# Kernel tuning notes

Hardware: AMD Instinct MI355X
Metric: run time of the kernel (lower is better)

## Reference

```python
import math
import jax
import jax.numpy as jnp
from jax import lax
import numpy as np

D_MODEL = 2048
BATCH = 1
SEQ = 8192
DEPTH = 4

N_MEM = 256
Q_BLOCK = 128
RMS_EPS = 1e-6
NEG_INF = -1e30
MAX_POS_OFFSET = 1024

S5_WIDTH = 1024
S5_GROUP = 16
S5_GROUPS = S5_WIDTH // S5_GROUP
S5_STATE = 64
S5_DT_MIN = 1e-3
S5_DT_MAX = 1e-1

FOX_HEADS = 8
FOX_HEAD_DIM = 128
FOX_WIDTH = FOX_HEADS * FOX_HEAD_DIM
FOX_FORGET_BIAS = 2.0

MEM_HEADS = 4
MEM_HEAD_DIM = 128
MEM_WIDTH = MEM_HEADS * MEM_HEAD_DIM

MLA_HEADS = 8
MLA_Q_RANK = 512
MLA_KV_RANK = 512
MLA_NOPE = 128
MLA_ROPE = 64
MLA_V = 128
MLA_WIDTH = MLA_HEADS * MLA_V
ROPE_THETA = 10000.0

NSA_HEADS = 8
NSA_KV_GROUPS = 2
NSA_HEAD_DIM = 128
NSA_WIDTH = NSA_HEADS * NSA_HEAD_DIM
NSA_KV = NSA_KV_GROUPS * NSA_HEAD_DIM
NSA_CMP_LEN = 32
NSA_CMP_STRIDE = 16
NSA_CMP_HIDDEN = 256
NSA_SLC_BLOCK = 64
NSA_SLC_TOPK = 16
NSA_WINDOW = 512
FORCE_SCORE = 1e6

T5_BUCKETS = 32
T5_MAX_DIST = 1024

N_EVEN = (DEPTH + 1) // 2
N_ODD = DEPTH // 2
EVEN_SPLITS = (S5_WIDTH, S5_WIDTH, FOX_WIDTH, FOX_WIDTH, FOX_WIDTH, FOX_HEADS, FOX_WIDTH, MEM_WIDTH, MEM_WIDTH)
ODD_SPLITS = (MLA_Q_RANK, MLA_KV_RANK, MLA_ROPE, MLA_WIDTH, NSA_WIDTH, NSA_KV, NSA_KV, NSA_KV, NSA_KV, NSA_KV, NSA_KV, 3 * NSA_HEADS, NSA_WIDTH, MEM_WIDTH, MEM_WIDTH)
EVEN_IN = sum(EVEN_SPLITS)
ODD_IN = sum(ODD_SPLITS)
MIX_WIDTH = S5_WIDTH + FOX_WIDTH + MEM_WIDTH


def rms_norm(x, g):
    xf = x.astype(jnp.float32)
    y = xf * lax.rsqrt(jnp.mean(xf * xf, axis=-1, keepdims=True) + RMS_EPS)
    return (y * g.astype(jnp.float32)).astype(x.dtype)


def split_cols(h, sizes):
    return jnp.split(h, np.cumsum(sizes)[:-1].tolist(), axis=-1)


def rope(x, positions):
    half = x.shape[-1] // 2
    inv_freq = ROPE_THETA ** (-jnp.arange(half, dtype=jnp.float32) / half)
    ang = positions.astype(jnp.float32)[..., None] * inv_freq
    cos = jnp.cos(ang)[:, :, None, :]
    sin = jnp.sin(ang)[:, :, None, :]
    x1 = x[..., :half].astype(jnp.float32)
    x2 = x[..., half:].astype(jnp.float32)
    return jnp.concatenate([x1 * cos - x2 * sin, x1 * sin + x2 * cos], axis=-1).astype(x.dtype)


def t5_bucket(dist):
    n = jnp.maximum(dist, 0)
    max_exact = T5_BUCKETS // 2
    log_ratio = jnp.log(jnp.maximum(n, 1).astype(jnp.float32) / max_exact) / math.log(T5_MAX_DIST / max_exact)
    large = jnp.minimum(max_exact + (log_ratio * (T5_BUCKETS - max_exact)).astype(jnp.int32), T5_BUCKETS - 1)
    return jnp.where(n < max_exact, n, large)


def causal_block_attention(q, k, v, scale, log_decay=None):
    B_, L, H, _ = q.shape
    nblk = L // Q_BLOCK
    k_idx = jnp.arange(L)
    qb = q.reshape(B_, nblk, Q_BLOCK, H, -1).swapaxes(0, 1)
    cb = None if log_decay is None else log_decay.reshape(B_, nblk, Q_BLOCK, H).swapaxes(0, 1)
    ck = None if log_decay is None else log_decay.transpose(0, 2, 1)[:, :, None, :]

    def one_block(args):
        qi, ci, blk = args
        s = jnp.einsum('bqhd,bkhd->bhqk', qi, k, preferred_element_type=jnp.float32) * scale
        if ci is not None:
            s = s + ci.transpose(0, 2, 1)[..., None] - ck
        t = blk * Q_BLOCK + jnp.arange(Q_BLOCK)
        s = jnp.where(k_idx[None, :] <= t[:, None], s, NEG_INF)
        p = jax.nn.softmax(s, axis=-1)
        return jnp.einsum('bhqk,bkhd->bqhd', p.astype(v.dtype), v)

    o = lax.map(one_block, (qb, cb, jnp.arange(nblk)))
    return o.swapaxes(0, 1).reshape(B_, L, H, v.shape[-1])


def memory_attention(q, mem_kv):
    B_, L, _ = q.shape
    M = mem_kv.shape[1]
    qh = q.reshape(B_, L, MEM_HEADS, MEM_HEAD_DIM)
    km, vm = jnp.split(mem_kv, 2, axis=-1)
    km = km.reshape(B_, M, MEM_HEADS, MEM_HEAD_DIM)
    vm = vm.reshape(B_, M, MEM_HEADS, MEM_HEAD_DIM)
    s = jnp.einsum('blhd,bmhd->bhlm', qh, km, preferred_element_type=jnp.float32) * MEM_HEAD_DIM ** -0.5
    p = jax.nn.softmax(s, axis=-1)
    return jnp.einsum('bhlm,bmhd->blhd', p.astype(vm.dtype), vm).reshape(B_, L, MEM_WIDTH)


def s5_mixer(u, lam_re, lam_im, log_dt, b_re, b_im, c_re, c_im, d_skip, w_glu):
    f32 = jnp.float32
    B_, L, _ = u.shape
    uf = u.astype(f32).reshape(B_, L, S5_GROUPS, S5_GROUP)
    dt = jnp.exp(log_dt.astype(f32))[:, None]
    lr = lam_re.astype(f32)
    li = lam_im.astype(f32)
    mag = jnp.exp(lr * dt)
    ab_re = mag * jnp.cos(li * dt)
    ab_im = mag * jnp.sin(li * dt)
    den = lr * lr + li * li
    nr = ab_re - 1.0
    f_re = (nr * lr + ab_im * li) / den
    f_im = (ab_im * lr - nr * li) / den
    br = b_re.astype(f32)
    bim = b_im.astype(f32)
    bb_re = f_re[..., None] * br - f_im[..., None] * bim
    bb_im = f_re[..., None] * bim + f_im[..., None] * br
    bu_re = jnp.einsum('gpc,blgc->blgp', bb_re, uf)
    bu_im = jnp.einsum('gpc,blgc->blgp', bb_im, uf)
    a_re = jnp.broadcast_to(ab_re, bu_re.shape)
    a_im = jnp.broadcast_to(ab_im, bu_im.shape)

    def combine(e1, e2):
        a1r, a1i, b1r, b1i = e1
        a2r, a2i, b2r, b2i = e2
        return (a2r * a1r - a2i * a1i, a2r * a1i + a2i * a1r,
                a2r * b1r - a2i * b1i + b2r, a2r * b1i + a2i * b1r + b2i)

    _, _, xr, xi = lax.associative_scan(combine, (a_re, a_im, bu_re, bu_im), axis=1)
    y = (jnp.einsum('gcp,blgp->blgc', c_re.astype(f32), xr)
         - jnp.einsum('gcp,blgp->blgc', c_im.astype(f32), xi)
         + d_skip.astype(f32) * uf).reshape(B_, L, S5_WIDTH)
    z = jax.nn.gelu(y)
    z = z * jax.nn.sigmoid(z @ w_glu.astype(f32))
    return z.astype(u.dtype)


def mla_attention(c_q, c_kv, k_rope, positions, g_cq, g_ckv, w_uq, w_ukv):
    B_, L, _ = c_q.shape
    q = (rms_norm(c_q, g_cq) @ w_uq).reshape(B_, L, MLA_HEADS, MLA_NOPE + MLA_ROPE)
    q = jnp.concatenate([q[..., :MLA_NOPE], rope(q[..., MLA_NOPE:], positions)], axis=-1)
    kv = (rms_norm(c_kv, g_ckv) @ w_ukv).reshape(B_, L, MLA_HEADS, MLA_NOPE + MLA_V)
    kr = rope(k_rope[:, :, None, :], positions)
    k = jnp.concatenate([kv[..., :MLA_NOPE], jnp.broadcast_to(kr, (B_, L, MLA_HEADS, MLA_ROPE))], axis=-1)
    v = kv[..., MLA_NOPE:]
    o = causal_block_attention(q, k, v, (MLA_NOPE + MLA_ROPE) ** -0.5)
    return o.reshape(B_, L, MLA_WIDTH)


def nsa_attention(q, k_cmp, v_cmp, k_slc, v_slc, k_win, v_win, gate_logits, positions, t5_table, cmp_pe, cmp_w1, cmp_w2):
    f32 = jnp.float32
    B_, L, _ = q.shape
    G = NSA_KV_GROUPS
    R = NSA_HEADS // NSA_KV_GROUPS
    dh = NSA_HEAD_DIM
    scale = dh ** -0.5
    nblk = L // Q_BLOCK
    qh = q.reshape(B_, L, G, R, dh)
    k_cmp, v_cmp, k_slc, v_slc, k_win, v_win = [t.reshape(B_, L, G, dh) for t in (k_cmp, v_cmp, k_slc, v_slc, k_win, v_win)]
    gates = jax.nn.sigmoid(gate_logits.astype(f32)).reshape(B_, L, G, R, 3)

    n_cmp = (L - NSA_CMP_LEN) // NSA_CMP_STRIDE + 1
    cmp_idx = np.arange(n_cmp)[:, None] * NSA_CMP_STRIDE + np.arange(NSA_CMP_LEN)[None, :]

    def compress(t, pe, w1, w2):
        blocks = t[:, cmp_idx] + pe[None, None, :, None, :]
        blocks = blocks.transpose(0, 1, 3, 2, 4).reshape(B_, n_cmp, G, NSA_CMP_LEN * dh)
        return jax.nn.gelu(blocks @ w1) @ w2

    kc = compress(k_cmp, cmp_pe[0], cmp_w1[0], cmp_w2[0])
    vc = compress(v_cmp, cmp_pe[1], cmp_w1[1], cmp_w2[1])
    cmp_end = cmp_idx[:, -1]
    cmp_end_j = jnp.asarray(cmp_end)
    pos_cmp = positions[:, cmp_end]

    n_slc = L // NSA_SLC_BLOCK
    n_top = min(NSA_SLC_TOPK, n_slc)
    cs = np.arange(n_cmp) * NSA_CMP_STRIDE
    ss = np.arange(n_slc) * NSA_SLC_BLOCK
    ov = np.clip(np.minimum(cs[:, None] + NSA_CMP_LEN, ss[None, :] + NSA_SLC_BLOCK) - np.maximum(cs[:, None], ss[None, :]), 0, None) / NSA_CMP_LEN
    overlap = jnp.asarray(ov, jnp.float32)
    k_slc_g = k_slc.transpose(0, 2, 1, 3)
    v_slc_g = v_slc.transpose(0, 2, 1, 3)

    k_win_p = jnp.pad(k_win, ((0, 0), (NSA_WINDOW, 0), (0, 0), (0, 0)))
    v_win_p = jnp.pad(v_win, ((0, 0), (NSA_WINDOW, 0), (0, 0), (0, 0)))
# ... rest of the reference not shown
```

## Files before the change

kernel.hip:

```cpp
#include <hip/hip_runtime.h>
#include <hip/hip_cooperative_groups.h>
#include <cstdio>
#include <cstdint>
namespace cg = cooperative_groups;

typedef unsigned short bf16;
typedef short bf16x8 __attribute__((ext_vector_type(8)));
typedef float f32x16 __attribute__((ext_vector_type(16)));
typedef float f32x4 __attribute__((ext_vector_type(4)));
typedef __bf16 bf2v __attribute__((ext_vector_type(2)));
typedef float f2v __attribute__((ext_vector_type(2)));

#define DI __device__ __forceinline__
#define MFMA32(a, b, c) __builtin_amdgcn_mfma_f32_32x32x16_bf16((a), (b), (c), 0, 0, 0)

#ifndef LB2
#define LB2 2
#endif
#ifndef REP_PH
#define REP_PH -1
#endif
#ifndef PHM
#define PHM 1023
#endif
#ifndef MULTI_LAUNCH
#define MULTI_LAUNCH 0
#endif

constexpr int L = 8192;
constexpr int DM = 2048;
constexpr int NPE = 7296;
constexpr int NPO = 6784;
constexpr int EVEN_IN = 7176;
constexpr int ODD_IN = 6744;
constexpr int MIXW = 2560;
constexpr float LOG2E = 1.4426950408889634f;
constexpr float NEG = -1e30f;
constexpr float EPS = 1e-6f;

constexpr size_t MB = 1024 * 1024;
constexpr size_t WS_WIN = 0;
constexpr size_t WS_WOUT = WS_WIN + 30 * MB;
constexpr size_t WS_WMEM = WS_WOUT + 10 * MB;
constexpr size_t WS_WMISC = WS_WMEM + 4 * MB;
constexpr size_t WS_XN = WS_WMISC + 8 * MB;
constexpr size_t WS_MEMN = WS_XN + 32 * MB;
constexpr size_t WS_P = WS_MEMN + 1 * MB;
constexpr size_t WS_MIXED = WS_P + 114 * MB;
constexpr size_t WS_MEMK = WS_MIXED + 40 * MB;
constexpr size_t WS_MEMVT = WS_MEMK + 256 * 1024;
constexpr size_t WS_ROPEC = WS_MEMVT + 256 * 1024;
constexpr size_t WS_ROPES = WS_ROPEC + 1 * MB;
constexpr size_t WS_FLOG = WS_ROPES + 1 * MB;
constexpr size_t WS_CUML = WS_FLOG + 1 * MB;
constexpr size_t WS_CT = WS_CUML + 256 * 1024;
constexpr size_t WS_S5P = WS_CT + 4096;
constexpr size_t WS_S5E = WS_S5P + 1 * MB;
constexpr size_t WS_CMPB = WS_S5E + 2 * MB;
constexpr size_t WS_CTR = WS_CMPB + 64 * 1024;
constexpr size_t WS_BAR = WS_CTR + 4096;
constexpr size_t WS_POSMAX = WS_BAR + 16384;
constexpr size_t WS_VAR = WS_POSMAX + 4096;
constexpr size_t WS_Z = WS_VAR;
constexpr size_t WS_VTFOX = WS_Z + 16 * MB;
constexpr size_t WS_QMLA = WS_VAR;
constexpr size_t WS_KMLA = WS_QMLA + 24 * MB;
constexpr size_t WS_VTMLA = WS_KMLA + 16 * MB;
constexpr size_t WS_VTSLC = WS_VTMLA + 16 * MB;
constexpr size_t WS_VTWIN = WS_VTSLC + 4 * MB;
constexpr size_t WS_HID = WS_VTWIN + 4 * MB;
constexpr size_t WS_KC = WS_HID + 1 * MB;
constexpr size_t WS_VCT = WS_KC + 256 * 1024;
constexpr size_t WS_NSAO = WS_VCT + 256 * 1024;
constexpr size_t WS_END = WS_NSAO + 32 * MB;
constexpr size_t WM_GLU = 0;
constexpr size_t WM_UQ = 0;
constexpr size_t WM_UKV = WM_UQ + 1536 * 512 * 2;
constexpr size_t WM_W1 = WM_UKV + 2048 * 512 * 2;
constexpr size_t WM_W2 = WM_W1 + 2 * 256 * 4096 * 2;

constexpr int SM_EXTRA = 73728;
constexpr int SM_TOTAL = 73728 + 1024;

struct Params {
  const float *x, *mem;
  const int* pos;
  const float *norm_g, *mem_norm_g, *final_norm_g, *t5, *w_out, *mem_w_kv, *even_w_in, *lam_re, *lam_im, *log_dt,
      *b_re, *b_im, *c_re, *c_im, *s5_d, *w_glu, *fox_b_f, *odd_w_in, *g_cq, *g_ckv, *w_uq, *w_ukv, *cmp_pe,
      *cmp_w1, *cmp_w2;
  float* out;
  char* ws;
};

DI unsigned pack2(float a, float b) {
  f2v v = {a, b};
  bf2v r = __builtin_convertvector(v, bf2v);
  return __builtin_bit_cast(unsigned, r);
}
DI float bflo(unsigned u) { return __uint_as_float(u << 16); }
// ... 14 lines not shown
DI float wave_sum(float v) {
#pragma unroll
  for (int o = 32; o > 0; o >>= 1) v += __shfl_xor(v, o);
  return v;
}
DI uint4 pack8(const float* v) {
  uint4 u;
  u.x = pack2(v[0], v[1]); u.y = pack2(v[2], v[3]); u.z = pack2(v[4], v[5]); u.w = pack2(v[6], v[7]);
  return u;
}

struct CvtSeg {
  const float* src; int lds; int sc0; bf16* dst; int dr0; int ncols; int npad; int K; const float* kscale;
};
DI int cvt_count(const CvtSeg& s) { return (s.K >> 6) * (s.npad >> 6); }
DI void cvt_tile(const CvtSeg& s, int tile, char* smem) {
  float* T = (float*)smem;
  const int tid = otid();
  const int nkt = s.K >> 6;
  const int kt = tile % nkt, nt = tile / nkt;
  const int k0 = kt * 64, n0 = nt * 64;
  __syncthreads();
#pragma unroll
  for (int i = 0; i < 16; ++i) {
    int idx = tid + 256 * i;
    int k = idx >> 6, n = idx & 63;
    float v = 0.f;
    if (n0 + n < s.ncols) {
      v = s.src[(size_t)(k0 + k) * s.lds + s.sc0 + n0 + n];
      if (s.kscale) v *= s.kscale[k0 + k];
    }
    T[k * 65 + n] = v;
  }
  __syncthreads();
#pragma unroll
  for (int j = 0; j < 2; ++j) {
    int c = tid + 256 * j;
    int n = c >> 3, kc = (c & 7) * 8;
    float v[8];
#pragma unroll
    for (int e = 0; e < 8; ++e) v[e] = T[(kc + e) * 65 + n];
    *(uint4*)(s.dst + (size_t)(s.dr0 + n0 + n) * s.K + k0 + kc) = pack8(v);
  }
}

enum { SET_IN_EVEN = 0, SET_IN_ODD, SET_OUT, SET_MEM, SET_MISC_EVEN, SET_MISC_ODD };
DI int cvt_nseg(int set) {
  switch (set) {
    case SET_IN_EVEN: return 3;
    case SET_IN_ODD: return 5;
    case SET_OUT: return 1;
    case SET_MEM: return 1;
    case SET_MISC_EVEN: return 1;
    default: return 6;
  }
// ... 392 lines not shown
      pu.y = pack2(s[kb][8 * s2 + 2], s[kb][8 * s2 + 3]);
      pu.z = pack2(s[kb][8 * s2 + 4], s[kb][8 * s2 + 5]);
      pu.w = pack2(s[kb][8 * s2 + 6], s[kb][8 * s2 + 7]);
      bf16x8 pf = __builtin_bit_cast(bf16x8, pu);
#pragma unroll
      for (int d = 0; d < 4; ++d) {
        const bf16* vp = Vs + (d * 32 + r) * 68 + st * 16 + 4 * h;
        uint2 lo = *(const uint2*)vp;
        uint2 hi = *(const uint2*)(vp + 8);
        uint4 vu = make_uint4(lo.x, lo.y, hi.x, hi.y);
        bf16x8 vf = __builtin_bit_cast(bf16x8, vu);
        o[d] = MFMA32(vf, pf, o[d]);
      }
    }
  }
}

template <int DK, int FM>
DI void attn_tile_c(const bf16x8 (&qf)[DK / 16], f32x16 (&o)[4], float& m, float& l, const char* smem, float sc, float c) {
  const int lane = otid() & 63, r = lane & 31, h = lane >> 5;
  const bf16* Ks = (const bf16*)smem;
  const bf16* Vs = (const bf16*)(smem + AT_VS);
  const float* auxs = (const float*)(smem + AT_AUX);
  f32x16 s[2];
#pragma unroll
  for (int kb = 0; kb < 2; ++kb) {
#pragma unroll
    for (int i = 0; i < 16; ++i) s[kb][i] = 0.f;
#pragma unroll
    for (int ks = 0; ks < DK / 16; ++ks) {
      bf16x8 a = *(const bf16x8*)(Ks + (kb * 32 + r) * (DK + 8) + ks * 16 + h * 8);
      s[kb] = MFMA32(a, qf[ks], s[kb]);
    }
  }
  float mx;
  if (FM == 2) {
    mx = m;
#pragma unroll
    for (int kb = 0; kb < 2; ++kb)
#pragma unroll
      for (int i = 0; i < 16; ++i) {
        float v = __builtin_fmaf(s[kb][i], sc, -auxs[kb * 32 + crow(i, h)]);
        s[kb][i] = v;
        mx = fmaxf(mx, v);
      }
  } else {
    float rm = s[0][0];
#pragma unroll
    for (int kb = 0; kb < 2; ++kb)
#pragma unroll
      for (int i = 0; i < 16; ++i) rm = fmaxf(rm, s[kb][i]);
    mx = fmaxf(m, __builtin_fmaf(rm, sc, c));
  }
  mx = fmaxf(mx, __shfl_xor(mx, 32));
  const float alpha = ex2(m - mx);
  m = mx;
  float psum = 0.f;
  const float off = c - mx;
#pragma unroll
  for (int kb = 0; kb < 2; ++kb)
#pragma unroll
    for (int i = 0; i < 16; ++i) {
      float pv = (FM == 2) ? ex2(s[kb][i] - mx) : ex2(__builtin_fmaf(s[kb][i], sc, off));
      s[kb][i] = pv;
      psum += pv;
    }
  l = l * alpha + psum;
  if (__builtin_amdgcn_ballot_w64(alpha != 1.f) != 0ull) {
#pragma unroll
    for (int d = 0; d < 4; ++d)
#pragma unroll
      for (int i = 0; i < 16; ++i) o[d][i] *= alpha;
  }
#pragma unroll
  for (int st = 0; st < 4; ++st) {
    const int kb = st >> 1, s2 = st & 1;
    uint4 pu;
    pu.x = pack2(s[kb][8 * s2 + 0], s[kb][8 * s2 + 1]);
    pu.y = pack2(s[kb][8 * s2 + 2], s[kb][8 * s2 + 3]);
    pu.z = pack2(s[kb][8 * s2 + 4], s[kb][8 * s2 + 5]);
    pu.w = pack2(s[kb][8 * s2 + 6], s[kb][8 * s2 + 7]);
    bf16x8 pf = __builtin_bit_cast(bf16x8, pu);
#pragma unroll
    for (int d = 0; d < 4; ++d) {
      const bf16* vp = Vs + (d * 32 + r) * 68 + st * 16 + 4 * h;
      uint2 lo = *(const uint2*)vp;
      uint2 hi = *(const uint2*)(vp + 8);
      uint4 vu = make_uint4(lo.x, lo.y, hi.x, hi.y);
      bf16x8 vf = __builtin_bit_cast(bf16x8, vu);
      o[d] = MFMA32(vf, pf, o[d]);
    }
  }
}

struct NoHook { DI void operator()(int, const f32x16&) const {} };

template <int DK, bool PV, bool PF, class Ctx>
DI void attn_run(const bf16x8 (&qf)[DK / 16], f32x16 (&o)[4], float& m, float& l, const bf16* K1, int ldk1,
                 const bf16* K2, int ldk2, const bf16* Vt, int ldv, int first, Ctx& ctx, char* smem) {
  const int tid = otid();
  int tcur = first;
  if (tcur < 0) return;
  constexpr int CPR = DK / 8;
  constexpr int NKC = DK / 32;
  uint4 rk0, rk1, rk2, rk3, rk4 = make_uint4(0, 0, 0, 0), rk5 = make_uint4(0, 0, 0, 0), rv[4];
  float raux;
  bf16* Ks = (bf16*)smem;
  bf16* Vs = (bf16*)(smem + AT_VS);
  auto ldk = [&](int i, int key0) -> uint4 {
    int c = otid() + 256 * i;
    int row = c / CPR, cc = c % CPR;
    const bf16* src;
    if (DK == 128 || cc < 16) src = K1 + (size_t)(key0 + row) * ldk1 + cc * 8;
// ... 196 lines not shown
  static constexpr bool ALWAYS_FAST = true;
  DI bool fast(int) const { return true; }
  DI float fconst(int t) const { return mine(t) ? bfar : NEG; }
  DI void hook(int, const f32x16&, int) const {}
};
struct CtxWin {
  int tq, posq, last; float sc; const float* lutr; const int* pos;
  DI int next(int t) const { return t + 1 <= last ? t + 1 : -1; }
  DI float aux(int key) const { return __int_as_float(pos[key]); }
  DI bool skip(int) const { return false; }
  DI float score(float s, int key, float ax, int) const {
    bool valid = key <= tq && (tq - key) < 512;
    int d = posq - __float_as_int(ax);
    d = d < 0 ? 0 : (d > 799 ? 799 : d);
    return valid ? s * sc + lutr[d] : NEG;
  }
  static constexpr int FMODE = 0;
  static constexpr bool ALWAYS_FAST = false;
  DI bool fast(int) const { return false; }
  DI float fconst(int) const { return 0.f; }
  DI void hook(int, const f32x16&, int) const {}
};

#define XB_TMO      128
#define XB_XCNT(j)  (256  + 64 * (j))
#define XB_XSUB(j)  (1280 + 64 * (j))
#define XB_XGEN(j)  (2304 + 64 * (j))
#define XB_TOP      3328
#define XB_TOPGEN   3392
#define XCD_BAR_WORDS 3456
#define XB_SPIN_CAP (1u << 18)
#define LAS __attribute__((address_space(3)))

__device__ __forceinline__ unsigned xb_ld(unsigned* p)              { return __hip_atomic_load(p, __ATOMIC_RELAXED, __HIP_MEMORY_SCOPE_AGENT); }
__device__ __forceinline__ unsigned xb_add(unsigned* p, unsigned v) { return __hip_atomic_fetch_add(p, v, __ATOMIC_RELAXED, __HIP_MEMORY_SCOPE_AGENT); }
__device__ __forceinline__ unsigned xb_xcc_id() { return (unsigned)__builtin_amdgcn_s_getreg((3 << 11) | 20) & 0xFu; }
#define XB_SPIN(cond, bar) do { unsigned _sp = 0; while (cond) { __builtin_amdgcn_s_sleep(1); \
    if ((++_sp & 255u) == 0u) { if (xb_ld(&(bar)[XB_TMO])) break; if (_sp > XB_SPIN_CAP) { atomicAdd(&(bar)[XB_TMO], 1u); break; } } } } while (0)

struct XcdBarrier {
    unsigned* bar; unsigned x;
    volatile LAS unsigned* st;
};

__device__ __forceinline__ XcdBarrier xcd_barrier_post(unsigned* bar, volatile LAS unsigned* st) {
    XcdBarrier b; b.bar = bar; b.x = xb_xcc_id(); b.st = st;
// ... 30 lines not shown
            const unsigned og = xb_add(&bar[XB_TOP], 1u);
            const unsigned tg = og / nx;
            if (og + 1u == (tg + 1u) * nx) xb_add(&bar[XB_TOPGEN], 1u);
            else XB_SPIN(xb_ld(&bar[XB_TOPGEN]) == tg, bar);
            __builtin_amdgcn_fence(__ATOMIC_ACQUIRE, "agent");
            xb_add(&bar[XB_XGEN(b.x)], 1u);
            asm volatile("s_waitcnt vmcnt(0)" ::: "memory");
        } else {
            XB_SPIN(xb_ld(&bar[XB_XGEN(b.x)]) == gen, bar);
            __builtin_amdgcn_fence(__ATOMIC_ACQUIRE, "agent");
            asm volatile("s_waitcnt vmcnt(0)" ::: "memory");
        }
    }
    __syncthreads();
}


__global__ void __launch_bounds__(256, LB2) mega(Params p, int ph_lo, int ph_hi) {
  __shared__ __attribute__((aligned(16))) char smem[SM_TOTAL];
  __shared__ int s_task;
  __shared__ uint4 xb_words;
  if (threadIdx.x == 0) xb_words = make_uint4(0u, 0u, 0u, 0u);
  __syncthreads();
  XcdBarrier xbar = xcd_barrier_post((unsigned*)(p.ws + WS_BAR), (volatile LAS unsigned*)&xb_words);
  const int bid = blockIdx.x, nb = gridDim.x;

  for (int ph = ph_lo; ph <= ph_hi; ++ph) {
    if (ph > ph_lo) {
      if (ph == ph_lo + 1) cg::this_grid().sync();
      else xcd_barrier(xbar);
    }
    const int nrep = (ph == REP_PH) ? 2 : 1;
    for (int rep = 0; rep < nrep; ++rep) {
    if (rep) cg::this_grid().sync();
    const int tid = otid(), lane = tid & 63, w = tid >> 6, r = lane & 31, h = lane >> 5;
    const int vb = (bid & 7) * (nb >> 3) + (bid >> 3);
    char* ws = p.ws + (tid - (int)threadIdx.x);
    bf16* XN = (bf16*)(ws + WS_XN);
    bf16* P = (bf16*)(ws + WS_P);
    bf16* MIXED = (bf16*)(ws + WS_MIXED);
    float* ROPEC = (float*)(ws + WS_ROPEC);
    float* ROPES = (float*)(ws + WS_ROPES);
    float* hbuf = p.out;
    int* CTR = (int*)(ws + WS_CTR);
    auto fetch_task = [&](int* ctr) {
      __syncthreads();
      if (tid == 0) s_task = atomicAdd(ctr, 1);
      __syncthreads();
      return s_task;
    };
    const int layer = ph == 0 ? 0 : (ph - 1) / 6;
    const int sub = ph == 0 ? -1 : (ph - 1) % 6;
    const bool even = (layer & 1) == 0;
    const int li = layer >> 1;
    const int NP = even ? NPE : NPO;

    if ((PHM & 1) && (ph == 0 || sub == 5)) {
      if (ph == 0) {
        if (bid == 0 && tid < 64) CTR[tid] = 0;
        if (bid == 1 % nb && tid < 128) {
          int mx = p.pos[tid * 64];
          for (int q = 1; q < 64; ++q) mx = max(mx, p.pos[tid * 64 + q]);
          ((int*)(ws + WS_POSMAX))[tid] = mx;
        }
        for (int i = bid * 256 + tid; i < L * 32; i += nb * 256) {
          int t = i >> 5, f = i & 31;
          float inv = powf(10000.f, -(float)f / 32.f);
          float ang = (float)p.pos[t] * inv;
          ROPEC[i] = cosf(ang);
          ROPES[i] = sinf(ang);
        }
        for (int row = bid * 4 + w; row < 256; row += nb * 4)
          norm_row_bf16(p.mem + (size_t)row * DM, p.mem_norm_g, (bf16*)(ws + WS_MEMN) + (size_t)row * DM, lane);
      }
      const int nl = ph == 0 ? 0 : layer + 1;
      if (nl < 4) {
        const float* src = ph == 0 ? p.x : hbuf;
        for (int row = bid * 4 + w; row < L; row += nb * 4)
          norm_row_bf16(src + (size_t)row * DM, p.norm_g + nl * DM, XN + (size_t)row * DM, lane);
      } else {
        for (int row = bid * 4 + w; row < L; row += nb * 4) norm_row_f32(hbuf + (size_t)row * DM, p.final_norm_g, lane);
      }
    }
    if ((PHM & 2) && (ph == 0 || sub == 4)) {
      const int nl = ph == 0 ? 0 : layer + 1;
      if (nl < 4) {
        const bool ne = (nl & 1) == 0;
        const int nli = nl >> 1;
        const int s0 = ne ? SET_IN_EVEN : SET_IN_ODD, s2 = ne ? SET_MISC_EVEN : SET_MISC_ODD;
        const int c0 = cvt_set_count(p, s0, nli), c1 = cvt_set_count(p, SET_MEM, nl), c2 = cvt_set_count(p, s2, nli);
        const int cx = ne ? 16 : 32;
        for (int t = bid; t < c0 + c1 + c2 + cx; t += nb) {
          if (t < c0) cvt_set_task(p, s0, nli, t, smem);
          else if (t < c0 + c1) cvt_set_task(p, SET_MEM, nl, t - c0, smem);
          else if (t < c0 + c1 + c2) cvt_set_task(p, s2, nli, t - c0 - c1, smem);
          else {
            int e = t - c0 - c1 - c2;
            if (ne) {
              float* S5P = (float*)(ws + WS_S5P);
              int gp = e * 256 + tid;
              int g = gp >> 6;
              float dt = expf(p.log_dt[nli * 64 + g]);
              float lr = p.lam_re[nli * 4096 + gp], lim = p.lam_im[nli * 4096 + gp];
              float mag = expf(lr * dt);
              float abr = mag * cosf(lim * dt), abi = mag * sinf(lim * dt);
              float den = lr * lr + lim * lim;
              float nr = abr - 1.f;
              float fre = (nr * lr + abi * lim) / den;
              float fim = (abi * lr - nr * lim) / den;
              S5P[gp] = abr;
              S5P[4096 + gp] = abi;
              float ar = abr, ai = abi;
#pragma unroll
              for (int q = 0; q < 7; ++q) { float nr2 = ar * ar - ai * ai; ai = 2.f * ar * ai; ar = nr2; }
              S5P[8192 + gp] = ar;
              S5P[12288 + gp] = ai;
              const float* br = p.b_re + (size_t)nli * 65536 + gp * 16;
              const float* bi = p.b_im + (size_t)nli * 65536 + gp * 16;
#pragma unroll
              for (int c = 0; c < 16; ++c) {
                S5P[16384 + gp * 16 + c] = fre * br[c] - fim * bi[c];
                S5P[16384 + 65536 + gp * 16 + c] = fre * bi[c] + fim * br[c];
              }
            } else {
              int which = e >> 4, part = e & 15;
              const float* pe = p.cmp_pe + (size_t)(nli * 2 + which) * 4096 + part * 256;
              const float* w1 = p.cmp_w1 + ((size_t)(nli * 2 + which) * 4096 + part * 256) * 256 + tid;
              float acc = 0.f;
#pragma unroll 8
              for (int k = 0; k < 256; ++k) acc += pe[k] * w1[(size_t)k * 256];
              ((float*)(ws + WS_CMPB))[(which * 16 + part) * 256 + tid] = acc;
            }
          }
        }
      }
    }
    if ((PHM & 4) && sub == 0) {
      const int ntn = (NP / 128 + 1) / 2;
      const int n_in = 64 * ntn;
      const bf16* Win = (const bf16*)(ws + WS_WIN);
      for (int t = vb; t < n_in + 16; t += nb) {
        if (t < n_in) {
          int tm, tn;
          tile_map(t, ntn, tm, tn);
          const int m0 = tm * 128;
          int n0 = tn * 256;
          const int nhalf = (n0 + 128 < NP) ? 2 : 1;
          ALin af{XN + (size_t)m0 * DM, DM};
          if (even) {
            gemm_tile2(af, Win + (size_t)n0 * DM, DM, DM, smem, n0, nhalf, [&](const float* Cs) {
              if (n0 >= 4096 && n0 < 5120) {
                bf16* VT = (bf16*)(ws + WS_VTFOX);
                epi_cols(Cs, [&](int col, int r8, const float* v) {
                  *(uint4*)(VT + (size_t)(n0 - 4096 + col) * L + m0 + r8) = pack8(v);
                });
              } else if (n0 == 7168) {
                float* FL = (float*)(ws + WS_FLOG);
// ... 33 lines not shown
          }
        } else {
          const int t2 = t - n_in;
          const int m0 = (t2 >> 3) * 128, n0 = (t2 & 7) * 128;
          ALin af{(const bf16*)(ws + WS_MEMN) + (size_t)m0 * DM, DM};
          gemm_tile(af, (const bf16*)(ws + WS_WMEM) + (size_t)n0 * DM, DM, DM, smem, [&](const float* Cs) {
            if (n0 < 512) {
              bf16* MK = (bf16*)(ws + WS_MEMK);
              epi_rows(Cs, [&](int row, int cc, const float* v) {
                *(uint4*)(MK + (size_t)(m0 + row) * 512 + n0 + cc) = pack8(v);
              });
            } else {
              bf16* MV = (bf16*)(ws + WS_MEMVT);
              epi_cols(Cs, [&](int col, int r8, const float* v) {
                *(uint4*)(MV + (size_t)(n0 - 512 + col) * 256 + m0 + r8) = pack8(v);
              });
            }
          });
        }
      }
    }

    auto mem_attn_task = [&](int t) {
      const int qt = t >> 2, head = t & 3;
      const int tq = qt * 128 + w * 32 + r;
      const int qcol = even ? 6144 : 5632, gcol = even ? 6656 : 6144;
      bf16x8 qf[8];
      load_q<128>(qf, P + (size_t)tq * NP + qcol + head * 128, h);
      f32x16 o[4];
      zero_o(o);
      float m = NEG, l = 0.f;
      CtxMem ctx{0.08838834764831845f * LOG2E};
      attn_run<128, true, true>(qf, o, m, l, (const bf16*)(ws + WS_MEMK) + head * 128, 512, nullptr, 0,
                          (const bf16*)(ws + WS_MEMVT) + (size_t)head * 128 * 256, 256, 0, ctx, smem);
      float lt = l + __shfl_xor(l, 32);
      store_out_A(o, 1.f / lt, P + (size_t)tq * NP + gcol + head * 128, MIXED + (size_t)tq * MIXW + 2048 + head * 128, h);
    };

    if ((PHM & 8) && sub == 1 && even) {
      const int cw = cvt_set_count(p, SET_OUT, layer);
      const int n_s5 = 1024, n_cum = 64, n_mem = 256;
      for (int t = bid; t < n_mem + n_s5 + n_cum + cw; t += nb) {
        if (t < n_mem) {
          mem_attn_task(t);
        } else if (t < n_mem + n_s5) {
          const int t2 = t - n_mem;
// ... 41 lines not shown
            float v1 = x1 >= 0.f ? -log1pf(expf(-x1)) : x1 - log1pf(expf(x1));
            float s = v0 + v1;
            float inc = s;
#pragma unroll
            for (int o = 1; o < 64; o <<= 1) {
              float n = __shfl_up(inc, o);
              if (lane >= o) inc += n;
            }
            float excl = inc - s;
            CUML[(size_t)head * L + t0] = excl + v0;
            CUML[(size_t)head * L + t0 + 1] = excl + v0 + v1;
            if (lane == 63) CT[head * 64 + ch] = inc;
          }
        } else {
          cvt_set_task(p, SET_OUT, layer, t - n_mem - n_s5 - n_cum, smem);
        }
      }
    }
    if ((PHM & 16) && sub == 2 && even) {
      const int n_fox = 512, n_s5 = 1024;
      for (;;) {
        const int t = fetch_task(CTR + ph);
        if (t >= n_fox + n_s5) break;
        if (t < n_fox) {
          const int qt = 63 - (t >> 3), head = t & 7;
          const int q0w = qt * 128 + w * 32, tq = q0w + r;
          float* cpre = (float*)(smem + AT_X0);
          __syncthreads();
          if (tid < 64) {
            const float* CT = (const float*)(ws + WS_CT) + head * 64;
            float acc = 0.f;
            for (int c = 0; c < tid; ++c) acc += CT[c];
            cpre[tid] = acc;
          }
          __syncthreads();
          const float* cuml = (const float*)(ws + WS_CUML) + (size_t)head * L;
          bf16x8 qf[8];
          load_q<128>(qf, P + (size_t)tq * NPE + 2048 + head * 128, h);
          f32x16 o[4];
          zero_o(o);
          float m = NEG, l = 0.f;
          CtxFox ctx{tq, q0w, 2 * qt + 1, 0.08838834764831845f * LOG2E, cuml, cpre};
          attn_run<128, true, true>(qf, o, m, l, P + 3072 + head * 128, NPE, nullptr, 0,
                              (const bf16*)(ws + WS_VTFOX) + (size_t)head * 128 * L, L, 0, ctx, smem);
          float lt = l + __shfl_xor(l, 32);
          store_out_A(o, 1.f / lt, P + (size_t)tq * NPE + 5120 + head * 128, MIXED + (size_t)tq * MIXW + 1024 + head * 128, h);
        } else {
          const int t2 = t - n_fox;
          const int ch = t2 >> 4, gq = t2 & 15;
          float* us = (float*)smem;
          float* xs = (float*)(smem + 32768) + w * 16 * 132;
          __syncthreads();
          for (int i = tid; i < 128 * 8; i += 256) {
            int tt = i >> 3, c8 = (i & 7) * 8;
            uint4 u = *(const uint4*)(P + (size_t)(ch * 128 + tt) * NPE + gq * 64 + c8);
            float* d = us + tt * 64 + c8;
// ... 105 lines not shown
            rsx[tid] = b;
          }
          ACmp af{P + (which ? 3328 : 3072), m0};
          bf16* HID = (bf16*)(ws + WS_HID) + (size_t)which * 1024 * 256;
          gemm_tile(af, (const bf16*)(ws + WS_WMISC + WM_W1) + (size_t)which * 256 * 4096 + (size_t)n0 * 4096, 4096, 4096,
                    smem, [&](const float* Cs) {
                      epi_rows(Cs, [&](int row, int cc, const float* v) {
                        float o[8];
#pragma unroll
                        for (int e = 0; e < 8; ++e) o[e] = gelu_t(v[e] + rsx[cc + e]);
                        *(uint4*)(HID + (size_t)(m0 + row) * 256 + n0 + cc) = pack8(o);
                      });
                    });
        } else if (t < n_c1 + n_q + n_kv) {
          const int t2 = t - n_c1;
          const bool isq = t2 < n_q;
          const int t3 = isq ? t2 : t2 - n_q;
          const int ntn = isq ? 12 : 16;
          int tm, tn;
          tile_map(t3, ntn, tm, tn);
          const int m0 = tm * 128, n0 = tn * 128;
          const bf16* Ab = P + (size_t)m0 * NPO + (isq ? 0 : 512);
          __syncthreads();
          for (int rr = 0; rr < 32; ++rr) {
            int row = w * 32 + rr;
            uint4 u = *(const uint4*)(Ab + (size_t)row * NPO + lane * 8);
            float a0 = bflo(u.x), a1 = bfhi(u.x), a2 = bflo(u.y), a3 = bfhi(u.y), a4 = bflo(u.z), a5 = bfhi(u.z),
                  a6 = bflo(u.w), a7 = bfhi(u.w);
            float ss = a0 * a0 + a1 * a1 + a2 * a2 + a3 * a3 + a4 * a4 + a5 * a5 + a6 * a6 + a7 * a7;
            ss = wave_sum(ss);
            if (lane == 0) rsx[row] = rsqrtf(ss * (1.f / 512.f) + EPS);
          }
          ALin af{Ab, NPO};
          if (isq) {
            bf16* QM = (bf16*)(ws + WS_QMLA);
            gemm_tile(af, (const bf16*)(ws + WS_WMISC + WM_UQ) + (size_t)n0 * 512, 512, 512, smem, [&](const float* Cs) {
              const int md = n0 % 192;
              const int ropehalf = md == 128 ? 0 : (md == 64 ? 1 : -1);
              epi_rows(Cs, [&](int row, int cc, const float* v) {
                if ((cc >> 6) == ropehalf) return;
                float o[8];
                float sc = rsx[row];
#pragma unroll
                for (int e = 0; e < 8; ++e) o[e] = v[e] * sc;
                *(uint4*)(QM + (size_t)(m0 + row) * 1536 + n0 + cc) = pack8(o);
              });
              if (ropehalf >= 0) {
                epi_rope(Cs, ropehalf * 64, m0, ROPEC, ROPES, 1.f, [&](int row, int cl, const float* v) {
                  float o[8];
                  float sc = rsx[row];
#pragma unroll
                  for (int e = 0; e < 8; ++e) o[e] = v[e] * sc;
                  *(uint4*)(QM + (size_t)(m0 + row) * 1536 + n0 + ropehalf * 64 + cl) = pack8(o);
                });
// ... 51 lines not shown
              for (int i = tid; i < 128 * 128; i += 256) {
                int row = i & 127, col = i >> 7;
                int gr = m0 + row;
                int n = gr >> 1, g = gr & 1;
                VC[((size_t)g * 128 + col) * 512 + n] = f2bf(Cs[row * 132 + col]);
              }
            }
          });
        }
      }
    }
    if ((PHM & 256) && sub == 3 && !even) {
      const int* pos = p.pos;
      float* lut = (float*)(smem + AT_X0);
      float* imp = (float*)(smem + AT_IMP);
      unsigned* sel = (unsigned*)(smem + AT_SEL);
      const float* GT = (const float*)(ws + WS_FLOG);
      float* NSAO = (float*)(ws + WS_NSAO);
      for (;;) {
        const int tt_ = fetch_task(CTR + ph);
        if (tt_ >= 1024) break;
        const int t = tt_ >> 1;
        const int tid = otid(), lane = tid & 63, w = tid >> 6, r = lane & 31, h = lane >> 5;
        if ((tt_ & 1) == 0) {
          const int qt = 63 - (t >> 3), head = t & 7;
          const int q0w = qt * 128 + w * 32, tq = q0w + r;
          bf16x8 qf[12];
          load_q<192>(qf, (const bf16*)(ws + WS_QMLA) + (size_t)tq * 1536 + head * 192, h);
          f32x16 o[4];
          zero_o(o);
          float m = NEG, l = 0.f;
          CtxCausal ctx{tq, q0w, 2 * qt + 1, 0.07216878364870322f * LOG2E};
          attn_run<192, true, true>(qf, o, m, l, (const bf16*)(ws + WS_KMLA) + head * 128, 1024, P + 6656, NPO,
                              (const bf16*)(ws + WS_VTMLA) + (size_t)head * 128 * L, L, 0, ctx, smem);
          float lt = l + __shfl_xor(l, 32);
          store_out_A(o, 1.f / lt, P + (size_t)tq * NPO + 1024 + head * 128, MIXED + (size_t)tq * MIXW + head * 128, h);
          continue;
        }
        const int qt = 255 - (t >> 1), g = t & 1;
        const int q0 = qt * 32;
        const int hr = r >> 3, qi = r & 7;
        const int ql = w * 8 + qi;
        const int tq = q0 + ql;
        const int head = g * 4 + hr;
        const int posq = pos[tq];
        __syncthreads();
// ... 122 lines not shown
          m = NEG; l = 0.f;
          attn_run<128, true, false>(qf, o, m, l, P + 4096 + g * 128, NPO, nullptr, 0,
                              (const bf16*)(ws + WS_VTWIN) + (size_t)g * 128 * L, L, kfirst, cwn, smem);
          lt = l + __shfl_xor(l, 32);
          float gs = sigm(GT[(size_t)tq * 24 + head * 3 + 2]) / lt;
          const bf16* grow = P + (size_t)tq * NPO + 4608 + head * 128;
          bf16* mrow = MIXED + (size_t)tq * MIXW + 1024 + head * 128;
#pragma unroll
          for (int d = 0; d < 4; ++d)
#pragma unroll
            for (int i4 = 0; i4 < 4; ++i4) {
              int dv0 = d * 32 + 8 * i4 + 4 * h;
              float4 v = *(float4*)(orow + dv0);
              v.x += o[d][4 * i4] * gs; v.y += o[d][4 * i4 + 1] * gs; v.z += o[d][4 * i4 + 2] * gs; v.w += o[d][4 * i4 + 3] * gs;
              uint2 gu = *(const uint2*)(grow + dv0);
              uint2 ou;
              ou.x = pack2(v.x * silu(bflo(gu.x)), v.y * silu(bfhi(gu.x)));
              ou.y = pack2(v.z * silu(bflo(gu.y)), v.w * silu(bfhi(gu.y)));
              *(uint2*)(mrow + dv0) = ou;
            }
        }
      }
    }
    if ((PHM & 512) && sub == 4) {
      const float* hin = layer == 0 ? p.x : hbuf;
      for (int t = vb; t < 64 * 8; t += nb) {
        int tm, tn;
        tile_map(t, 8, tm, tn);
        const int m0 = tm * 128;
        int n0 = tn * 256;
        ALin af{MIXED + (size_t)m0 * MIXW, MIXW};
        gemm_tile2(af, (const bf16*)(ws + WS_WOUT) + (size_t)n0 * MIXW, MIXW, MIXW, smem, n0, 2, [&](const float* Cs) {
          const int tid2 = otid();
#pragma unroll
          for (int j = 0; j < 16; ++j) {
            int c = tid2 + 256 * j;
            int row = c >> 5, cc = (c & 31) * 4;
            float4 a = *(const float4*)(Cs + row * 132 + cc);
            float4 hv = *(const float4*)(hin + (size_t)(m0 + row) * DM + n0 + cc);
            hv.x += a.x; hv.y += a.y; hv.z += a.z; hv.w += a.w;
            *(float4*)(hbuf + (size_t)(m0 + row) * DM + n0 + cc) = hv;
          }
        });
      }
    }
    }
// ... 43 lines not shown
```

Baseline: 5.373 ms.

## Move next-layer weight conversion into attention phases and restructure attention tile

Relocates conversion of next-layer weights to bf16 from the output-projection phase into the tail of the attention phase. There it is pulled through a dynamic task counter in chunks of four, so idle blocks absorb it while heavy attention tasks finish. The attention tile now processes the two key sub-blocks sequentially with an unconditional rescale, which shortens register live ranges. Smaller changes: float4 loads in the conversion tile, a shuffle-based prefix scan for the FoX cumulative constants, batched wave reductions in the MLA RMS step, and kernarg-based pointer reloads to ease register pressure. The workspace layout is also shifted so the GLU and MLA weights no longer overlap, which risks extra footprint.

```diff
diff --git a/kernel.hip b/kernel.hip
--- a/kernel.hip
+++ b/kernel.hip
@@ -43,7 +43,7 @@
 constexpr size_t WS_WOUT = WS_WIN + 30 * MB;
 constexpr size_t WS_WMEM = WS_WOUT + 10 * MB;
 constexpr size_t WS_WMISC = WS_WMEM + 4 * MB;
-constexpr size_t WS_XN = WS_WMISC + 8 * MB;
+constexpr size_t WS_XN = WS_WMISC + 10 * MB;
 constexpr size_t WS_MEMN = WS_XN + 32 * MB;
 constexpr size_t WS_P = WS_MEMN + 1 * MB;
 constexpr size_t WS_MIXED = WS_P + 114 * MB;
@@ -74,7 +74,7 @@
 constexpr size_t WS_NSAO = WS_VCT + 256 * 1024;
 constexpr size_t WS_END = WS_NSAO + 32 * MB;
 constexpr size_t WM_GLU = 0;
-constexpr size_t WM_UQ = 0;
+constexpr size_t WM_UQ = 2 * MB;
 constexpr size_t WM_UKV = WM_UQ + 1536 * 512 * 2;
 constexpr size_t WM_W1 = WM_UKV + 2048 * 512 * 2;
 constexpr size_t WM_W2 = WM_W1 + 2 * 256 * 4096 * 2;
@@ -135,15 +135,15 @@
   const int k0 = kt * 64, n0 = nt * 64;
   __syncthreads();
 #pragma unroll
-  for (int i = 0; i < 16; ++i) {
-    int idx = tid + 256 * i;
-    int k = idx >> 6, n = idx & 63;
-    float v = 0.f;
-    if (n0 + n < s.ncols) {
-      v = s.src[(size_t)(k0 + k) * s.lds + s.sc0 + n0 + n];
-      if (s.kscale) v *= s.kscale[k0 + k];
-    }
-    T[k * 65 + n] = v;
+  for (int i = 0; i < 4; ++i) {
+    const int k = i * 16 + (tid >> 4), n4 = (tid & 15) * 4;
+    float4 v = make_float4(0.f, 0.f, 0.f, 0.f);
+    if (n0 + n4 < s.ncols) {
+      v = *(const float4*)(s.src + (size_t)(k0 + k) * s.lds + s.sc0 + n0 + n4);
+      if (s.kscale) { float sc = s.kscale[k0 + k]; v.x *= sc; v.y *= sc; v.z *= sc; v.w *= sc; }
+    }
+    float* d = T + k * 65 + n4;
+    d[0] = v.x; d[1] = v.y; d[2] = v.z; d[3] = v.w;
   }
   __syncthreads();
 #pragma unroll
@@ -582,73 +582,91 @@
   const bf16* Ks = (const bf16*)smem;
   const bf16* Vs = (const bf16*)(smem + AT_VS);
   const float* auxs = (const float*)(smem + AT_AUX);
-  f32x16 s[2];
-#pragma unroll
-  for (int kb = 0; kb < 2; ++kb) {
-#pragma unroll
-    for (int i = 0; i < 16; ++i) s[kb][i] = 0.f;
-#pragma unroll
-    for (int ks = 0; ks < DK / 16; ++ks) {
-      bf16x8 a = *(const bf16x8*)(Ks + (kb * 32 + r) * (DK + 8) + ks * 16 + h * 8);
-      s[kb] = MFMA32(a, qf[ks], s[kb]);
-    }
+  f32x16 s0, s1;
+#pragma unroll
+  for (int i = 0; i < 16; ++i) { s0[i] = 0.f; s1[i] = 0.f; }
+#pragma unroll
+  for (int ks = 0; ks < DK / 16; ++ks) {
+    bf16x8 a = *(const bf16x8*)(Ks + r * (DK + 8) + ks * 16 + h * 8);
+    s0 = MFMA32(a, qf[ks], s0);
+  }
+#pragma unroll
+  for (int ks = 0; ks < DK / 16; ++ks) {
+    bf16x8 a = *(const bf16x8*)(Ks + (32 + r) * (DK + 8) + ks * 16 + h * 8);
+    s1 = MFMA32(a, qf[ks], s1);
   }
   float mx;
   if (FM == 2) {
     mx = m;
 #pragma unroll
-    for (int kb = 0; kb < 2; ++kb)
-#pragma unroll
-      for (int i = 0; i < 16; ++i) {
-        float v = __builtin_fmaf(s[kb][i], sc, -auxs[kb * 32 + crow(i, h)]);
-        s[kb][i] = v;
-        mx = fmaxf(mx, v);
-      }
+    for (int i = 0; i < 16; ++i) {
+      float v = __builtin_fmaf(s0[i], sc, -auxs[crow(i, h)]);
+      s0[i] = v;
+      mx = fmaxf(mx, v);
+    }
   } else {
-    float rm = s[0][0];
-#pragma unroll
-    for (int kb = 0; kb < 2; ++kb)
-#pragma unroll
-      for (int i = 0; i < 16; ++i) rm = fmaxf(rm, s[kb][i]);
+    float rm = s0[0];
+#pragma unroll
+    for (int i = 1; i < 16; ++i) rm = fmaxf(rm, s0[i]);
     mx = fmaxf(m, __builtin_fmaf(rm, sc, c));
   }
   mx = fmaxf(mx, __shfl_xor(mx, 32));
   const float alpha = ex2(m - mx);
   m = mx;
+  const float off = c - mx;
+#pragma unroll
+  for (int d = 0; d < 4; ++d)
+#pragma unroll
+    for (int i = 0; i < 16; ++i) o[d][i] *= alpha;
+  l *= alpha;
   float psum = 0.f;
-  const float off = c - mx;
-#pragma unroll
-  for (int kb = 0; kb < 2; ++kb)
-#pragma unroll
-    for (int i = 0; i < 16; ++i) {
-      float pv = (FM == 2) ? ex2(s[kb][i] - mx) : ex2(__builtin_fmaf(s[kb][i], sc, off));
-      s[kb][i] = pv;
-      psum += pv;
-    }
-  l = l * alpha + psum;
-  if (__builtin_amdgcn_ballot_w64(alpha != 1.f) != 0ull) {
-#pragma unroll
-    for (int d = 0; d < 4; ++d)
-#pragma unroll
-      for (int i = 0; i < 16; ++i) o[d][i] *= alpha;
-  }
-#pragma unroll
-  for (int st = 0; st < 4; ++st) {
-    const int kb = st >> 1, s2 = st & 1;
+#pragma unroll
+  for (int i = 0; i < 16; ++i) {
+    float pv = (FM == 2) ? ex2(s0[i] - mx) : ex2(__builtin_fmaf(s0[i], sc, off));
+    s0[i] = pv;
+    psum += pv;
+  }
+#pragma unroll
+  for (int s2 = 0; s2 < 2; ++s2) {
     uint4 pu;
-    pu.x = pack2(s[kb][8 * s2 + 0], s[kb][8 * s2 + 1]);
-    pu.y = pack2(s[kb][8 * s2 + 2], s[kb][8 * s2 + 3]);
-    pu.z = pack2(s[kb][8 * s2 + 4], s[kb][8 * s2 + 5]);
-    pu.w = pack2(s[kb][8 * s2 + 6], s[kb][8 * s2 + 7]);
+    pu.x = pack2(s0[8 * s2 + 0], s0[8 * s2 + 1]);
+    pu.y = pack2(s0[8 * s2 + 2], s0[8 * s2 + 3]);
+    pu.z = pack2(s0[8 * s2 + 4], s0[8 * s2 + 5]);
+    pu.w = pack2(s0[8 * s2 + 6], s0[8 * s2 + 7]);
     bf16x8 pf = __builtin_bit_cast(bf16x8, pu);
 #pragma unroll
     for (int d = 0; d < 4; ++d) {
-      const bf16* vp = Vs + (d * 32 + r) * 68 + st * 16 + 4 * h;
+      const bf16* vp = Vs + (d * 32 + r) * 68 + s2 * 16 + 4 * h;
       uint2 lo = *(const uint2*)vp;
       uint2 hi = *(const uint2*)(vp + 8);
       uint4 vu = make_uint4(lo.x, lo.y, hi.x, hi.y);
-      bf16x8 vf = __builtin_bit_cast(bf16x8, vu);
-      o[d] = MFMA32(vf, pf, o[d]);
+      o[d] = MFMA32(__builtin_bit_cast(bf16x8, vu), pf, o[d]);
+    }
+  }
+#pragma unroll
+  for (int i = 0; i < 16; ++i) {
+    float pv;
+    if (FM == 2) pv = ex2(__builtin_fmaf(s1[i], sc, -auxs[32 + crow(i, h)]) - mx);
+    else pv = ex2(__builtin_fmaf(s1[i], sc, off));
+    s1[i] = pv;
+    psum += pv;
+  }
+  l += psum;
+#pragma unroll
+  for (int s2 = 0; s2 < 2; ++s2) {
+    uint4 pu;
+    pu.x = pack2(s1[8 * s2 + 0], s1[8 * s2 + 1]);
+    pu.y = pack2(s1[8 * s2 + 2], s1[8 * s2 + 3]);
+    pu.z = pack2(s1[8 * s2 + 4], s1[8 * s2 + 5]);
+    pu.w = pack2(s1[8 * s2 + 6], s1[8 * s2 + 7]);
+    bf16x8 pf = __builtin_bit_cast(bf16x8, pu);
+#pragma unroll
+    for (int d = 0; d < 4; ++d) {
+      const bf16* vp = Vs + (d * 32 + r) * 68 + (2 + s2) * 16 + 4 * h;
+      uint2 lo = *(const uint2*)vp;
+      uint2 hi = *(const uint2*)(vp + 8);
+      uint4 vu = make_uint4(lo.x, lo.y, hi.x, hi.y);
+      o[d] = MFMA32(__builtin_bit_cast(bf16x8, vu), pf, o[d]);
     }
   }
 }
@@ -891,6 +909,62 @@
   DI void hook(int, const f32x16&, int) const {}
 };
 
+DI int cvt_next_count(const Params& p, int nl) {
+      const bool ne = (nl & 1) == 0;
+      const int nli = nl >> 1;
+      return cvt_set_count(p, ne ? SET_IN_EVEN : SET_IN_ODD, nli) + cvt_set_count(p, SET_MEM, nl) +
+             cvt_set_count(p, ne ? SET_MISC_EVEN : SET_MISC_ODD, nli) + (ne ? 16 : 32);
+}
+DI void cvt_next(const Params& p, char* smem, int nl, int t) {
+  char* ws = p.ws;
+      const bool ne = (nl & 1) == 0;
+      const int nli = nl >> 1;
+      const int s0 = ne ? SET_IN_EVEN : SET_IN_ODD, s2 = ne ? SET_MISC_EVEN : SET_MISC_ODD;
+      const int c0 = cvt_set_count(p, s0, nli), c1 = cvt_set_count(p, SET_MEM, nl), c2 = cvt_set_count(p, s2, nli);
+      if (t < c0) cvt_set_task(p, s0, nli, t, smem);
+      else if (t < c0 + c1) cvt_set_task(p, SET_MEM, nl, t - c0, smem);
+      else if (t < c0 + c1 + c2) cvt_set_task(p, s2, nli, t - c0 - c1, smem);
+      else {
+            const int tid = otid();
+            int e = t - c0 - c1 - c2;
+            if (ne) {
+              float* S5P = (float*)(ws + WS_S5P);
+              int gp = e * 256 + tid;
+              int g = gp >> 6;
+              float dt = expf(p.log_dt[nli * 64 + g]);
+              float lr = p.lam_re[nli * 4096 + gp], lim = p.lam_im[nli * 4096 + gp];
+              float mag = expf(lr * dt);
+              float abr = mag * cosf(lim * dt), abi = mag * sinf(lim * dt);
+              float den = lr * lr + lim * lim;
+              float nr = abr - 1.f;
+              float fre = (nr * lr + abi * lim) / den;
+              float fim = (abi * lr - nr * lim) / den;
+              S5P[gp] = abr;
+              S5P[4096 + gp] = abi;
+              float ar = abr, ai = abi;
+#pragma unroll
+              for (int q = 0; q < 7; ++q) { float nr2 = ar * ar - ai * ai; ai = 2.f * ar * ai; ar = nr2; }
+              S5P[8192 + gp] = ar;
+              S5P[12288 + gp] = ai;
+              const float* br = p.b_re + (size_t)nli * 65536 + gp * 16;
+              const float* bi = p.b_im + (size_t)nli * 65536 + gp * 16;
+#pragma unroll
+              for (int c = 0; c < 16; ++c) {
+                S5P[16384 + gp * 16 + c] = fre * br[c] - fim * bi[c];
+                S5P[16384 + 65536 + gp * 16 + c] = fre * bi[c] + fim * br[c];
+              }
+            } else {
+              int which = e >> 4, part = e & 15;
+              const float* pe = p.cmp_pe + (size_t)(nli * 2 + which) * 4096 + part * 256;
+              const float* w1 = p.cmp_w1 + ((size_t)(nli * 2 + which) * 4096 + part * 256) * 256 + tid;
+              float acc = 0.f;
+#pragma unroll 8
+              for (int k = 0; k < 256; ++k) acc += pe[k] * w1[(size_t)k * 256];
+              ((float*)(ws + WS_CMPB))[(which * 16 + part) * 256 + tid] = acc;
+            }
+      }
+}
+
 #define XB_TMO      128
 #define XB_XCNT(j)  (256  + 64 * (j))
 #define XB_XSUB(j)  (1280 + 64 * (j))
@@ -967,20 +1041,30 @@
   __shared__ uint4 xb_words;
   if (threadIdx.x == 0) xb_words = make_uint4(0u, 0u, 0u, 0u);
   __syncthreads();
-  XcdBarrier xbar = xcd_barrier_post((unsigned*)(p.ws + WS_BAR), (volatile LAS unsigned*)&xb_words);
+  (void)xcd_barrier_post((unsigned*)(p.ws + WS_BAR), (volatile LAS unsigned*)&xb_words);
   const int bid = blockIdx.x, nb = gridDim.x;
 
   for (int ph = ph_lo; ph <= ph_hi; ++ph) {
     if (ph > ph_lo) {
       if (ph == ph_lo + 1) cg::this_grid().sync();
-      else xcd_barrier(xbar);
-    }
-    const int nrep = (ph == REP_PH) ? 2 : 1;
+      else {
+        XcdBarrier xb2;
+        xb2.bar = (unsigned*)(((const Params*)__builtin_amdgcn_kernarg_segment_ptr())->ws + WS_BAR);
+        xb2.x = xb_xcc_id();
+        xb2.st = (volatile LAS unsigned*)&xb_words;
+        xcd_barrier(xb2);
+      }
+    }
+    const int nrep = (REP_PH >= 0 && ph == REP_PH) ? 2 : 1;
     for (int rep = 0; rep < nrep; ++rep) {
     if (rep) cg::this_grid().sync();
     const int tid = otid(), lane = tid & 63, w = tid >> 6, r = lane & 31, h = lane >> 5;
     const int vb = (bid & 7) * (nb >> 3) + (bid >> 3);
-    char* ws = p.ws + (tid - (int)threadIdx.x);
+    int zoff_;
+    asm volatile("s_mov_b32 %0, 0" : "=s"(zoff_));
+    const Params& p = *(const Params*)((const char*)__builtin_amdgcn_kernarg_segment_ptr() + zoff_);
+    char* ws = p.ws;
+    char* const ws_ph = ws;
     bf16* XN = (bf16*)(ws + WS_XN);
     bf16* P = (bf16*)(ws + WS_P);
     bf16* MIXED = (bf16*)(ws + WS_MIXED);
@@ -1025,59 +1109,6 @@
           norm_row_bf16(src + (size_t)row * DM, p.norm_g + nl * DM, XN + (size_t)row * DM, lane);
       } else {
         for (int row = bid * 4 + w; row < L; row += nb * 4) norm_row_f32(hbuf + (size_t)row * DM, p.final_norm_g, lane);
-      }
-    }
-    if ((PHM & 2) && (ph == 0 || sub == 4)) {
-      const int nl = ph == 0 ? 0 : layer + 1;
-      if (nl < 4) {
-        const bool ne = (nl & 1) == 0;
-        const int nli = nl >> 1;
-        const int s0 = ne ? SET_IN_EVEN : SET_IN_ODD, s2 = ne ? SET_MISC_EVEN : SET_MISC_ODD;
-        const int c0 = cvt_set_count(p, s0, nli), c1 = cvt_set_count(p, SET_MEM, nl), c2 = cvt_set_count(p, s2, nli);
-        const int cx = ne ? 16 : 32;
-        for (int t = bid; t < c0 + c1 + c2 + cx; t += nb) {
-          if (t < c0) cvt_set_task(p, s0, nli, t, smem);
-          else if (t < c0 + c1) cvt_set_task(p, SET_MEM, nl, t - c0, smem);
-          else if (t < c0 + c1 + c2) cvt_set_task(p, s2, nli, t - c0 - c1, smem);
-          else {
-            int e = t - c0 - c1 - c2;
-            if (ne) {
-              float* S5P = (float*)(ws + WS_S5P);
-              int gp = e * 256 + tid;
-              int g = gp >> 6;
-              float dt = expf(p.log_dt[nli * 64 + g]);
-              float lr = p.lam_re[nli * 4096 + gp], lim = p.lam_im[nli * 4096 + gp];
-              float mag = expf(lr * dt);
-              float abr = mag * cosf(lim * dt), abi = mag * sinf(lim * dt);
-              float den = lr * lr + lim * lim;
-              float nr = abr - 1.f;
-              float fre = (nr * lr + abi * lim) / den;
-              float fim = (abi * lr - nr * lim) / den;
-              S5P[gp] = abr;
-              S5P[4096 + gp] = abi;
-              float ar = abr, ai = abi;
-#pragma unroll
-              for (int q = 0; q < 7; ++q) { float nr2 = ar * ar - ai * ai; ai = 2.f * ar * ai; ar = nr2; }
-              S5P[8192 + gp] = ar;
-              S5P[12288 + gp] = ai;
-              const float* br = p.b_re + (size_t)nli * 65536 + gp * 16;
-              const float* bi = p.b_im + (size_t)nli * 65536 + gp * 16;
-#pragma unroll
-              for (int c = 0; c < 16; ++c) {
-                S5P[16384 + gp * 16 + c] = fre * br[c] - fim * bi[c];
-                S5P[16384 + 65536 + gp * 16 + c] = fre * bi[c] + fim * br[c];
-              }
-            } else {
-              int which = e >> 4, part = e & 15;
-              const float* pe = p.cmp_pe + (size_t)(nli * 2 + which) * 4096 + part * 256;
-              const float* w1 = p.cmp_w1 + ((size_t)(nli * 2 + which) * 4096 + part * 256) * 256 + tid;
-              float acc = 0.f;
-#pragma unroll 8
-              for (int k = 0; k < 256; ++k) acc += pe[k] * w1[(size_t)k * 256];
-              ((float*)(ws + WS_CMPB))[(which * 16 + part) * 256 + tid] = acc;
-            }
-          }
-        }
       }
     }
     if ((PHM & 4) && sub == 0) {
@@ -1157,6 +1188,8 @@
     }
 
     auto mem_attn_task = [&](int t) {
+      const int tid = otid(), lane = tid & 63, w = tid >> 6, r = lane & 31, h = lane >> 5;
+      (void)tid;
       const int qt = t >> 2, head = t & 3;
       const int tq = qt * 128 + w * 32 + r;
       const int qcol = even ? 6144 : 5632, gcol = even ? 6656 : 6144;
@@ -1244,16 +1277,24 @@
       for (;;) {
         const int t = fetch_task(CTR + ph);
         if (t >= n_fox + n_s5) break;
+        const int tid = otid(), lane = tid & 63, w = tid >> 6, r = lane & 31, h = lane >> 5;
+        int zt_;
+        asm volatile("s_mov_b32 %0, 0" : "=s"(zt_));
+        char* const ws = ws_ph + zt_;
         if (t < n_fox) {
           const int qt = 63 - (t >> 3), head = t & 7;
           const int q0w = qt * 128 + w * 32, tq = q0w + r;
           float* cpre = (float*)(smem + AT_X0);
           __syncthreads();
           if (tid < 64) {
-            const float* CT = (const float*)(ws + WS_CT) + head * 64;
-            float acc = 0.f;
-            for (int c = 0; c < tid; ++c) acc += CT[c];
-            cpre[tid] = acc;
+            const float v0 = ((const float*)(ws + WS_CT))[head * 64 + tid];
+            float inc = v0;
+#pragma unroll
+            for (int of = 1; of < 64; of <<= 1) {
+              float n = __shfl_up(inc, of);
+              if (tid >= of) inc += n;
+            }
+            cpre[tid] = inc - v0;
           }
           __syncthreads();
           const float* cuml = (const float*)(ws + WS_CUML) + (size_t)head * L;
@@ -1405,14 +1446,21 @@
           const int m0 = tm * 128, n0 = tn * 128;
           const bf16* Ab = P + (size_t)m0 * NPO + (isq ? 0 : 512);
           __syncthreads();
-          for (int rr = 0; rr < 32; ++rr) {
-            int row = w * 32 + rr;
-            uint4 u = *(const uint4*)(Ab + (size_t)row * NPO + lane * 8);
-            float a0 = bflo(u.x), a1 = bfhi(u.x), a2 = bflo(u.y), a3 = bfhi(u.y), a4 = bflo(u.z), a5 = bfhi(u.z),
-                  a6 = bflo(u.w), a7 = bfhi(u.w);
-            float ss = a0 * a0 + a1 * a1 + a2 * a2 + a3 * a3 + a4 * a4 + a5 * a5 + a6 * a6 + a7 * a7;
-            ss = wave_sum(ss);
-            if (lane == 0) rsx[row] = rsqrtf(ss * (1.f / 512.f) + EPS);
+          for (int r8 = 0; r8 < 4; ++r8) {
+            float ssq[8];
+#pragma unroll
+            for (int q = 0; q < 8; ++q) {
+              int row = w * 32 + r8 * 8 + q;
+              uint4 u = *(const uint4*)(Ab + (size_t)row * NPO + lane * 8);
+              float a0 = bflo(u.x), a1 = bfhi(u.x), a2 = bflo(u.y), a3 = bfhi(u.y), a4 = bflo(u.z), a5 = bfhi(u.z),
+                    a6 = bflo(u.w), a7 = bfhi(u.w);
+              ssq[q] = a0 * a0 + a1 * a1 + a2 * a2 + a3 * a3 + a4 * a4 + a5 * a5 + a6 * a6 + a7 * a7;
+            }
+#pragma unroll
+            for (int q = 0; q < 8; ++q) {
+              float ss = wave_sum(ssq[q]);
+              if (lane == 0) rsx[w * 32 + r8 * 8 + q] = rsqrtf(ss * (1.f / 512.f) + EPS);
+            }
           }
           ALin af{Ab, NPO};
           if (isq) {
@@ -1510,6 +1558,9 @@
         if (tt_ >= 1024) break;
         const int t = tt_ >> 1;
         const int tid = otid(), lane = tid & 63, w = tid >> 6, r = lane & 31, h = lane >> 5;
+        int zt_;
+        asm volatile("s_mov_b32 %0, 0" : "=s"(zt_));
+        char* const ws = ws_ph + zt_;
         if ((tt_ & 1) == 0) {
           const int qt = 63 - (t >> 3), head = t & 7;
           const int q0w = qt * 128 + w * 32, tq = q0w + r;
@@ -1678,6 +1729,21 @@
         }
       }
     }
+    if ((PHM & 2) && (ph == 0 || (sub == 2 && even) || (sub == 3 && !even))) {
+      const int nl = ph == 0 ? 0 : layer + 1;
+      if (nl < 4) {
+        const int n_cv = cvt_next_count(p, nl), n_cv4 = (n_cv + 3) >> 2;
+        const bool dyn = ph != 0;
+        int t = dyn ? fetch_task(CTR + 32 + ph) : bid;
+        while (t < n_cv4) {
+          for (int q = 0; q < 4; ++q) {
+            const int ci = t * 4 + q;
+            if (ci < n_cv) cvt_next(p, smem, nl, ci);
+          }
+          t = dyn ? fetch_task(CTR + 32 + ph) : t + nb;
+        }
+      }
+    }
     if ((PHM & 512) && sub == 4) {
       const float* hin = layer == 0 ? p.x : hbuf;
       for (int t = vb; t < 64 * 8; t += nb) {
```

After: 5.277 ms. Within noise of the previous version (-1.8%).
